# Kernel optimization log

Measured on AMD Instinct MI355X. Metric: run time of the kernel, lower is better.

Reference implementation:

```python
import jax
import jax.numpy as jnp
from jax import lax
import numpy as np

D_MODEL = 1024
BATCH = 16
SEQ = 256
DEPTH = 2
DEC_BATCH = 2
DEC_SEQ = 4096
PAST_LEN = 512

GRID_W = 64
Q_BLOCK = 128
ROPE_THETA = 10000.0
EPS = 1e-6

GQA_HEADS = 8
GQA_KV_HEADS = 2
GQA_REP = GQA_HEADS // GQA_KV_HEADS
GQA_HEAD_DIM = 64
GQA_WIDTH = GQA_HEADS * GQA_HEAD_DIM
GQA_KV_WIDTH = GQA_KV_HEADS * GQA_HEAD_DIM
GLA_HEADS = 4
GLA_DK = 64
GLA_DV = 128
GLA_WIDTH = GLA_HEADS * GLA_DV
GLA_K_WIDTH = GLA_HEADS * GLA_DK
GLA_RANK = 16
GLA_NORMALIZER = 16.0
GLA_CHUNK = 64
MLA_HEADS = 4
MLA_Q_LORA = 256
MLA_KV_LORA = 256
MLA_NOPE_DIM = 64
MLA_ROPE_DIM = 32
MLA_V_DIM = 128
MLA_WIDTH = MLA_HEADS * MLA_V_DIM

IN_SPLITS = (GQA_WIDTH, GQA_KV_WIDTH, GQA_KV_WIDTH, GQA_WIDTH,
             GLA_K_WIDTH, GLA_K_WIDTH, GLA_WIDTH, GLA_WIDTH, GLA_RANK, GLA_RANK,
             MLA_Q_LORA, MLA_KV_LORA, MLA_ROPE_DIM, MLA_WIDTH,
             D_MODEL, D_MODEL, D_MODEL)
N_IN = sum(IN_SPLITS)


def rms_norm(x, g):
    xf = x.astype(jnp.float32)
    y = xf * lax.rsqrt(jnp.mean(xf * xf, axis=-1, keepdims=True) + EPS)
    return (y * g.astype(jnp.float32)).astype(x.dtype)


def rope_1d(x, pos):
    half = x.shape[-1] // 2
    freqs = ROPE_THETA ** (-jnp.arange(half, dtype=jnp.float32) / half)
    ang = pos[:, None] * freqs
    ang = ang.reshape((1, ang.shape[0]) + (1,) * (x.ndim - 3) + (half,))
    cos, sin = jnp.cos(ang), jnp.sin(ang)
    xf = x.astype(jnp.float32)
    x1, x2 = xf[..., :half], xf[..., half:]
    return jnp.concatenate([x1 * cos - x2 * sin, x1 * sin + x2 * cos], axis=-1).astype(x.dtype)


def axial_rope(x, row, col):
    h = x.shape[-1] // 2
    return jnp.concatenate([rope_1d(x[..., :h], row), rope_1d(x[..., h:], col)], axis=-1)


def block_attention(q, k, v):
    b, nq, g, r, dq = q.shape
    dv = v.shape[-1]
    scale = dq ** -0.5
    qb = q.reshape(b, nq // Q_BLOCK, Q_BLOCK, g, r, dq).swapaxes(0, 1)

    def one_block(qi):
        s = jnp.einsum('bqgrd,bkgd->bgrqk', qi, k).astype(jnp.float32) * scale
        p = jax.nn.softmax(s, axis=-1).astype(v.dtype)
        return jnp.einsum('bgrqk,bkgv->bqgrv', p, v)

    o = lax.map(one_block, qb)
    return o.swapaxes(0, 1).reshape(b, nq, g * r, dv)


def gla_chunked(q, k, v, log_a, s0):
    b, n, h, dk = q.shape
    dv = v.shape[-1]
    nc = n // GLA_CHUNK

    def chunks(t):
        return t.astype(jnp.float32).reshape((b, nc, GLA_CHUNK) + t.shape[2:]).swapaxes(0, 1)

    mask = jnp.tril(jnp.ones((GLA_CHUNK, GLA_CHUNK), dtype=bool))[None, :, :, None, None]

    def step(s, inp):
        qc, kc, vc, gc = inp
        cum = jnp.cumsum(gc, axis=1)
        last = cum[:, -1]
        o_inter = jnp.einsum('bchk,bhkv->bchv', qc * jnp.exp(cum), s)
        decay = jnp.exp(jnp.where(mask, cum[:, :, None] - cum[:, None, :], -jnp.inf))
        att = jnp.einsum('bihk,bjhk,bijhk->bhij', qc, kc, decay)
        o_intra = jnp.einsum('bhij,bjhv->bihv', att, vc)
        s_new = jnp.exp(last)[..., None] * s + jnp.einsum(
            'bjhk,bjhv->bhkv', kc * jnp.exp(last[:, None] - cum), vc)
        return s_new, o_inter + o_intra

    s_fin, o = lax.scan(step, s0.astype(jnp.float32), (chunks(q), chunks(k), chunks(v), chunks(log_a)))
    return o.swapaxes(0, 1).reshape(b, n, h, dv), s_fin


def gla_bidirectional(q, k, v, la_f, la_b, s0_f, s0_b):
    flip = lambda t: jnp.flip(t, axis=1)
    o_f, s_f = gla_chunked(q, k, v, la_f, s0_f)
    o_b, s_b = gla_chunked(flip(q), flip(k), flip(v), flip(la_b), s0_b)
    return o_f + flip(o_b), s_f, s_b


def modulation(cond, w, b):
    m = (jax.nn.silu(cond) @ w + b)[..., None, :]
    return jnp.split(m, 3, axis=-1)


def mixer(h, p, pos, cache):
    bsz, n, _ = h.shape
    z = h @ p['w_in']
    offs = [int(i) for i in np.cumsum(IN_SPLITS)[:-1]]
    (qa, ka, va, ga, qg, kg, vg, gg, rf, rb,
     qlat, kvlat, kr, gc, m1, m2, m3) = jnp.split(z, offs, axis=-1)
    is_ctx = cache is None

    qa = rms_norm(qa.reshape(bsz, n, GQA_KV_HEADS, GQA_REP, GQA_HEAD_DIM), p['g_q_norm'])
    ka = rms_norm(ka.reshape(bsz, n, GQA_KV_HEADS, GQA_HEAD_DIM), p['g_k_norm'])
    va = va.reshape(bsz, n, GQA_KV_HEADS, GQA_HEAD_DIM)
    if is_ctx:
        k_all, v_all = ka, va
    else:
        row, col = pos
        qa = axial_rope(qa, row, col)
        k_all = jnp.concatenate([cache['gqa_k'].astype(h.dtype), axial_rope(ka, row, col)], axis=1)
        v_all = jnp.concatenate([cache['gqa_v'].astype(h.dtype), va], axis=1)
    y_a = block_attention(qa, k_all, v_all).reshape(bsz, n, GQA_WIDTH)
    y_a = (y_a * jax.nn.silu(ga)) @ p['w_o_gqa']

    qg = qg.reshape(bsz, n, GLA_HEADS, GLA_DK) * (GLA_DK ** -0.5)
    kg = kg.reshape(bsz, n, GLA_HEADS, GLA_DK)
    vg = vg.reshape(bsz, n, GLA_HEADS, GLA_DV)
    la_f = jax.nn.log_sigmoid((rf @ p['w_gla_decay_fwd'] + p['b_gla_decay_fwd']).astype(jnp.float32))
    la_b = jax.nn.log_sigmoid((rb @ p['w_gla_decay_bwd'] + p['b_gla_decay_bwd']).astype(jnp.float32))
    la_f = la_f.reshape(bsz, n, GLA_HEADS, GLA_DK) / GLA_NORMALIZER
    la_b = la_b.reshape(bsz, n, GLA_HEADS, GLA_DK) / GLA_NORMALIZER
    if is_ctx:
        s0_f = jnp.zeros((bsz, GLA_HEADS, GLA_DK, GLA_DV), jnp.float32)
        s0_b = s0_f
    else:
        s0_f, s0_b = cache['gla_fwd'], cache['gla_bwd']
    o_g, s_f, s_b = gla_bidirectional(qg, kg, vg, la_f, la_b, s0_f, s0_b)
    o_g = rms_norm(o_g.astype(h.dtype), p['g_gla_out']).reshape(bsz, n, GLA_WIDTH)
    y_b = (o_g * jax.nn.silu(gg)) @ p['w_o_gla']

    cq = (rms_norm(qlat, p['g_mla_q']) @ p['w_mla_uq']).reshape(bsz, n, MLA_HEADS, MLA_NOPE_DIM + MLA_ROPE_DIM)
    q_nope, q_rope = cq[..., :MLA_NOPE_DIM], cq[..., MLA_NOPE_DIM:]
    ckv = rms_norm(kvlat, p['g_mla_kv'])
    if is_ctx:
        ckv_all, kr_all = ckv, kr
    else:
        q_rope = axial_rope(q_rope, row, col)
        kr_lat = axial_rope(kr[:, :, None, :], row, col)[:, :, 0]
        ckv_all = jnp.concatenate([cache['mla_ckv'].astype(h.dtype), ckv], axis=1)
        kr_all = jnp.concatenate([cache['mla_krope'].astype(h.dtype), kr_lat], axis=1)
    nk = ckv_all.shape[1]
    kv = (ckv_all @ p['w_mla_ukv']).reshape(bsz, nk, MLA_HEADS, MLA_NOPE_DIM + MLA_V_DIM)
    k_nope, v_c = kv[..., :MLA_NOPE_DIM], kv[..., MLA_NOPE_DIM:]
    k_c = jnp.concatenate(
        [k_nope, jnp.broadcast_to(kr_all[:, :, None, :], (bsz, nk, MLA_HEADS, MLA_ROPE_DIM))], axis=-1)
    q_c = jnp.concatenate([q_nope, q_rope], axis=-1)[:, :, :, None, :]
    y_c = block_attention(q_c, k_c, v_c).reshape(bsz, n, MLA_WIDTH)
    y_c = (y_c * jax.nn.silu(gc)) @ p['w_o_mla']

    merged = jax.nn.sigmoid(m1) * y_a + jax.nn.sigmoid(m2) * y_b + jax.nn.sigmoid(m3) * y_c
    out = merged @ p['w_out']
    ctx_tensors = (ka, va, ckv, kr, s_f, s_b) if is_ctx else None
    return out, ctx_tensors


def setup_inputs(seed: int = 0) -> dict:
    key = jax.random.key(seed)
    keys = iter(jax.random.split(key, 40))
    L, D = DEPTH, D_MODEL

    def nrm(shape, scale):
        return jax.random.normal(next(keys), shape, jnp.float32) * scale

    return {
        'x_prompt': nrm((BATCH, SEQ, D), 1.0),
        'x_sample': nrm((DEC_BATCH, DEC_SEQ, D), 1.0),
        'cache_gqa_k': nrm((DEC_BATCH, DEPTH, PAST_LEN, GQA_KV_HEADS, GQA_HEAD_DIM), 1.0),
        'cache_gqa_v': nrm((DEC_BATCH, DEPTH, PAST_LEN, GQA_KV_HEADS, GQA_HEAD_DIM), 1.0),
        'cache_mla_ckv': nrm((DEC_BATCH, DEPTH, PAST_LEN, MLA_KV_LORA), 1.0),
        'cache_mla_krope': nrm((DEC_BATCH, DEPTH, PAST_LEN, MLA_ROPE_DIM), 1.0),
        'state_gla_fwd': nrm((DEC_BATCH, DEPTH, GLA_HEADS, GLA_DK, GLA_DV), 0.5),
        'state_gla_bwd': nrm((DEC_BATCH, DEPTH, GLA_HEADS, GLA_DK, GLA_DV), 0.5),
        'c': nrm((DEC_BATCH, D), 1.0),
        'c_ctx': nrm((D,), 1.0),
        'w_mod': nrm((L, D, 3 * D), 0.5 * D ** -0.5),
        'b_mod': nrm((L, 3 * D), 0.02),
        'g_pre': 1.0 + nrm((L, D), 0.02),
        'g_post': 1.0 + nrm((L, D), 0.02),
        'w_in': nrm((L, D, N_IN), D ** -0.5),
        'g_q_norm': 1.0 + nrm((L, GQA_HEAD_DIM), 0.02),
        'g_k_norm': 1.0 + nrm((L, GQA_HEAD_DIM), 0.02),
        'w_gla_decay_fwd': nrm((L, GLA_RANK, GLA_K_WIDTH), GLA_RANK ** -0.5),
        'b_gla_decay_fwd': nrm((L, GLA_K_WIDTH), 0.1),
        'w_gla_decay_bwd': nrm((L, GLA_RANK, GLA_K_WIDTH), GLA_RANK ** -0.5),
        'b_gla_decay_bwd': nrm((L, GLA_K_WIDTH), 0.1),
        'g_gla_out': 1.0 + nrm((L, GLA_DV), 0.02),
        'g_mla_q': 1.0 + nrm((L, MLA_Q_LORA), 0.02),
        'g_mla_kv': 1.0 + nrm((L, MLA_KV_LORA), 0.02),
        'w_mla_uq': nrm((L, MLA_Q_LORA, MLA_HEADS * (MLA_NOPE_DIM + MLA_ROPE_DIM)), MLA_Q_LORA ** -0.5),
        'w_mla_ukv': nrm((L, MLA_KV_LORA, MLA_HEADS * (MLA_NOPE_DIM + MLA_V_DIM)), MLA_KV_LORA ** -0.5),
        'w_o_gqa': nrm((L, GQA_WIDTH, D), GQA_WIDTH ** -0.5),
        'w_o_gla': nrm((L, GLA_WIDTH, D), GLA_WIDTH ** -0.5),
        'w_o_mla': nrm((L, MLA_WIDTH, D), MLA_WIDTH ** -0.5),
        'w_out': nrm((L, D, D), D ** -0.5),
    }

# ... rest of the reference not shown
```

## Files before the change

### kernel.hip

```cpp
#include <hip/hip_runtime.h>
#include <hip/hip_cooperative_groups.h>
#include <cstdio>
namespace cg = cooperative_groups;

typedef unsigned short bfr;
typedef __attribute__((ext_vector_type(8))) short bf16x8;
typedef __attribute__((ext_vector_type(4))) float f32x4;
typedef __attribute__((ext_vector_type(4))) unsigned u32x4;
typedef __attribute__((ext_vector_type(2))) unsigned u32x2;

#define NROWS 12288
#define NCTX 4096
#define ZLD 6976
#define LDT 72
#define SMEM_SHORTS (4 * 128 * LDT)

#define C_QA 0
#define C_KA 512
#define C_VA 640
#define C_GA 768
#define C_QG 1280
#define C_KG 1536
#define C_VG 1792
#define C_GG 2304
// ... 1195 lines not shown
      gla_att(wid, g, l15, Qe, Ke, Att);
    }
    __syncthreads();
    {
      bf16x8 aa[2], qa[2];
#pragma unroll
      for (int kk = 0; kk < 2; kk++) {
        aa[kk] = *(const bf16x8*)(Att + (16 * wid + l15) * LDT + kk * 32 + g * 8);
        qa[kk] = *(const bf16x8*)(Qe + (16 * wid + l15) * LDT + kk * 32 + g * 8);
      }
#pragma unroll
      for (int nv = 0; nv < NVT; nv++) {
        f32x4 oc = (f32x4){0.f, 0.f, 0.f, 0.f};
#pragma unroll
        for (int kk = 0; kk < 2; kk++) {
          bf16x8 vb = *(const bf16x8*)(Vt + (16 * nv + l15) * LDT + kk * 32 + g * 8);
          oc = mfma16(aa[kk], vb, oc);
          bf16x8 sb = *(const bf16x8*)(St + (16 * nv + l15) * LDT + kk * 32 + g * 8);
          oc = mfma16(qa[kk], sb, oc);
        }
#pragma unroll
        for (int r = 0; r < 4; r++) {
          int i = 16 * wid + 4 * g + r;
          int tok = dir ? (N - 1 - (c * 64 + i)) : (c * 64 + i);
          OG[(long)(rowbase + tok) * 512 + h * 128 + vs0 + 16 * nv + l15] = f2bf(oc[r]);
        }
      }
    }
    __syncthreads();
#pragma unroll
    for (int mv = 0; mv < NVT; mv++) {
      st[mv] = stn[mv];
#pragma unroll
      for (int r = 0; r < 4; r++) St[(16 * mv + 4 * g + r) * LDT + 16 * wid + l15] = f2bf(st[mv][r]);
    }
  }
  __syncthreads();
  if (!lat) {
    float* so = p.out + (dir ? O_SB : O_SF) + ((long)((seq * 2 + l) * 4 + h)) * 8192 + (long)(16 * wid + l15) * 128 + vs0;
#pragma unroll
    for (int mv = 0; mv < NVT; mv++)
      *(float4*)(so + 16 * mv + 4 * g) = make_float4(st[mv][0], st[mv][1], st[mv][2], st[mv][3]);
  }
}

__device__ __forceinline__ void phase_mla_up(const Params& p, int l, bfr* sm) {
  bfr* Z = (bfr*)(p.ws + WS_Z);
  const float* rope = (const float*)(p.ws + WS_ROPE);
  const int lane = TIDX & 63, wid = TIDX >> 6, wr = wid >> 1, wc = wid & 1;
  const int g = lane >> 4;
  for (int t = blockIdx.x; t < 288 + 624 + 1024; t += gridDim.x) {
    if (t >= 912) {
      int i = t - 912;
      gla_prep_item(p, l, i >> 9, (i >> 7) & 3, (i >> 6) & 1, i & 63, sm);
      continue;
    }
    f32x4 acc[4][4];
#pragma unroll
    for (int a = 0; a < 4; a++)
#pragma unroll
      for (int b = 0; b < 4; b++) acc[a][b] = (f32x4){0.f, 0.f, 0.f, 0.f};
    if (t < 288) {
      int tn = t % 3, tm = t / 3;
      gemm128k64<4, true>((const bfr*)(p.ws + WS_WUQ) + (long)tn * 128 * 256, 256, 128, Z + (long)tm * 128 * ZLD + C_QL, ZLD, 256,
                    acc, sm);
      bfr* CQ = (bfr*)(p.ws + WS_CQ);
      const float qs = 0.10206207261596577f * 1.4426950408889634f;
#pragma unroll
      for (int pi = 0; pi < 4; pi++) {
        int nb = tn * 128 + wr * 64 + pi * 16;
        int wb = nb % 96;
        bool ropet = wb >= 64;
        int part = (wb - 64) >> 4;
#pragma unroll
        for (int qi = 0; qi < 4; qi++) {
          int tok = tm * 128 + wc * 64 + qi * 16 + (lane & 15);
          float y[4] = {acc[pi][qi][0], acc[pi][qi][1], acc[pi][qi][2], acc[pi][qi][3]};
          if (ropet) {
            bool lat = tok >= NCTX;
            int tl = (tok - NCTX) & 4095;
            int pos = part ? (tl & 63) : (tl >> 6);
            bool hi = (g & 2) != 0;
            int i0 = (g & 1) * 4;
#pragma unroll
            for (int r = 0; r < 4; r++) {
              float yp = __shfl_xor(y[r], 32);
              float c = rope[2048 + pos * 8 + i0 + r], s = rope[2560 + pos * 8 + i0 + r];
              float yr = hi ? (yp * s + y[r] * c) : (y[r] * c - yp * s);
              y[r] = lat ? yr : y[r];
            }
          }
          u32x2 o;
          o.x = pack2(y[0] * qs, y[1] * qs);
          o.y = pack2(y[2] * qs, y[3] * qs);
          *(u32x2*)(CQ + (long)tok * 384 + nb + g * 4) = o;
        }
      }
    } else {
      int t2 = t - 288;
      int tn = t2 % 6, tm = t2 / 6;
      const bfr* Q;
      long ldq;
      long kbase, vbase;
      int nk, key0;
      if (tm < 32) {
        Q = Z + (long)tm * 128 * ZLD + C_KV;
        ldq = ZLD;
        int s = tm >> 1;
        key0 = (tm & 1) * 128;
        nk = 256;
        kbase = (long)s * (4 * 256 * 64);
        vbase = (long)s * 131072;
      } else {
        int r = (tm - 32) * 128;
        int b = r / 4608, within = r % 4608;
        key0 = within;
        nk = 4608;
        kbase = 16l * (4 * 256 * 64) + (long)b * (4 * 4608 * 64);
        vbase = 16l * 131072 + (long)b * (4 * 128 * 4608);
        if (within < 512) {
          Q = (const bfr*)(p.ws + WS_CKVC) + (long)(b * 512 + within) * 256;
          ldq = 256;
        } else {
          Q = Z + (long)(NCTX + b * 4096 + within - 512) * ZLD + C_KV;
          ldq = ZLD;
        }
      }
      gemm128k64<4, true>((const bfr*)(p.ws + WS_WUKV) + (long)tn * 128 * 256, 256, 128, Q, ldq, 256, acc, sm);
      bfr* KN = (bfr*)(p.ws + WS_KNOPE);
      bfr* VTC = (bfr*)(p.ws + WS_VTC);
#pragma unroll
      for (int pi = 0; pi < 4; pi++) {
        int n0 = tn * 128 + wr * 64 + pi * 16 + g * 4;
        int head = n0 / 192, w = n0 % 192;
#pragma unroll
        for (int qi = 0; qi < 4; qi++) {
          int key = key0 + wc * 64 + qi * 16 + (lane & 15);
          if (w < 64) {
            u32x2 o;
            o.x = pack2(acc[pi][qi][0], acc[pi][qi][1]);
            o.y = pack2(acc[pi][qi][2], acc[pi][qi][3]);
            *(u32x2*)(KN + kbase + ((long)head * nk + key) * 64 + w) = o;
          } else {
#pragma unroll
            for (int r = 0; r < 4; r++)
              VTC[vbase + ((long)head * 128 + (w - 64) + r) * nk + key] = f2bf(acc[pi][qi][r]);
          }
        }
      }
    }
  }
}

template <int DQ, int DV, bool MLA, int NQB, bool DMA, int TP>
__device__ __forceinline__ void attn_item(const Params& p, int seq, int head, int qoff, bfr* sm, int dry) {
  constexpr int KLD = DQ + 8;
  constexpr int KSZ = DMA ? (MLA ? 6144 : 4096) : 64 * KLD;
  constexpr int VSZ = DMA ? DV * 64 : DV * LDT;
  constexpr int BUF = KSZ + VSZ;
  constexpr int NKK = DQ / 32;
  constexpr int NDV = DV / 16;
  constexpr int NVL = DV / 32;
  const int tid = TIDX, lane = tid & 63, wid = tid >> 6, g = lane >> 4, l15 = lane & 15;
  bfr* Z = (bfr*)(p.ws + WS_Z);
  const int sK = 2 * (l15 >> 2) + ((l15 >> 1) & 1), sR = ((l15 >> 3) & 1) * 2, sV = l15 >> 1;
  auto kaddr = [&](const bfr* Ks, int krow, int kk) -> const bfr* {
    if (DMA) return (kk < 2) ? (Ks + krow * 64 + (((kk * 4 + g) ^ sK) * 8)) : (Ks + 4096 + krow * 32 + ((g ^ sR) * 8));
    return Ks + krow * KLD + kk * 32 + g * 8;
  };
  auto vaddr = [&](const bfr* Vs, int d, int sx) -> const bfr* {
    if (DMA) return Vs + (d * 16 + l15) * 64 + (((sx * 4 + g) ^ sV) * 8);
    return Vs + (d * 16 + l15) * LDT + sx * 32 + g * 8;
  };
  const bool lat = seq >= 16;
  const int b = seq - 16;
  const int nk = lat ? 4608 : 256;
  const int rowbase = lat ? NCTX + b * 4096 : seq * 256;
  const int nkt = nk >> 6;

  bf16x8 qf[NQB][NKK];
#pragma unroll
  for (int qb = 0; qb < NQB; qb++) {
    int qrow = rowbase + qoff + wid * (16 * NQB) + qb * 16 + l15;
    const bfr* qp = MLA ? ((const bfr*)(p.ws + WS_CQ) + (long)qrow * 384 + head * 96) : (Z + (long)qrow * ZLD + C_QA + head * 64);
#pragma unroll
    for (int kk = 0; kk < NKK; kk++) qf[qb][kk] = *(const bf16x8*)(qp + kk * 32 + g * 8);
  }

  u32x4 rk[TP][2], rkr[TP], rv[TP][NVL];
  auto prefetch = [&](int pi) {
#pragma unroll
   for (int u = 0; u < TP; u++) {
    int k0 = (pi * TP + u) * 64;
    bool cache = lat && (k0 < 512);
    int tokrow0 = lat ? (NCTX + b * 4096 + k0 - 512) : (seq * 256 + k0);
    if (!MLA) {
      int kvh = head >> 2;
#pragma unroll
      for (int i = 0; i < 2; i++) {
        int c = tid + 256 * i;
        int kr_ = c >> 3, ch = c & 7;
        const bfr* src = cache ? ((const bfr*)(p.ws + WS_KCA) + (long)(b * 512 + k0 + kr_) * 128 + kvh * 64 + ch * 8)
                               : (Z + (long)(tokrow0 + kr_) * ZLD + C_KA + kvh * 64 + ch * 8);
        rk[u][i] = *(const u32x4*)src;
      }
      long vb = lat ? (16l * 32768 + (long)b * (2 * 64 * 4608)) : ((long)seq * 32768);
#pragma unroll
      for (int i = 0; i < NVL; i++) {
        int c = tid + 256 * i;
        int dv = c >> 3, ch = c & 7;
        rv[u][i] = *(const u32x4*)((const bfr*)(p.ws + WS_VTA) + vb + (long)(kvh * 64 + dv) * nk + k0 + ch * 8);
      }
    } else {
      long kb = lat ? (16l * (4 * 256 * 64) + (long)b * (4 * 4608 * 64)) : ((long)seq * (4 * 256 * 64));
#pragma unroll
      for (int i = 0; i < 2; i++) {
        int c = tid + 256 * i;
        int kr_ = c >> 3, ch = c & 7;
        rk[u][i] = *(const u32x4*)((const bfr*)(p.ws + WS_KNOPE) + kb + ((long)head * nk + k0 + kr_) * 64 + ch * 8);
      }
      {
        int kr_ = tid >> 2, ch = tid & 3;
        const bfr* src = cache ? ((const bfr*)(p.ws + WS_KRC) + (long)(b * 512 + k0 + kr_) * 32 + ch * 8)
                               : (Z + (long)(tokrow0 + kr_) * ZLD + C_KR + ch * 8);
        rkr[u] = *(const u32x4*)src;
      }
      long vb = lat ? (16l * 131072 + (long)b * (4 * 128 * 4608)) : ((long)seq * 131072);
#pragma unroll
      for (int i = 0; i < NVL; i++) {
        int c = tid + 256 * i;
        int dv = c >> 3, ch = c & 7;
        rv[u][i] = *(const u32x4*)((const bfr*)(p.ws + WS_VTC) + vb + (long)(head * 128 + dv) * nk + k0 + ch * 8);
      }
    }
   }
  };

  f32x4 o[NQB][NDV];
#pragma unroll
  for (int qb = 0; qb < NQB; qb++)
#pragma unroll
    for (int d = 0; d < NDV; d++) o[qb][d] = (f32x4){0.f, 0.f, 0.f, 0.f};
  float mrun[NQB];
  f32x4 lacc[NQB];
#pragma unroll
  for (int qb = 0; qb < NQB; qb++) { mrun[qb] = 0.f; lacc[qb] = (f32x4){0.f, 0.f, 0.f, 0.f}; }
  const bf16x8 ones = (bf16x8){(short)0x3F80, (short)0x3F80, (short)0x3F80, (short)0x3F80, (short)0x3F80, (short)0x3F80, (short)0x3F80, (short)0x3F80};

  auto dma_issue = [&](int pi, bfr* stg0) {
#pragma unroll
   for (int u = 0; u < TP; u++) {
    bfr* stg = stg0 + u * BUF;
    const int k0 = (pi * TP + u) * 64;
    const bool cache = lat && (k0 < 512);
    const int tokrow0 = lat ? (NCTX + b * 4096 + k0 - 512) : (seq * 256 + k0);
    const int cK = (tid & 7) ^ (((tid >> 6) & 3) * 2 + ((tid >> 4) & 1));
    const int cV = (tid & 7) ^ ((tid >> 4) & 7);
    if (MLA) {
      const long kb = lat ? (16l * (4 * 256 * 64) + (long)b * (4 * 4608 * 64)) : ((long)seq * (4 * 256 * 64));
      const long vb = lat ? (16l * 131072 + (long)b * (4 * 128 * 4608)) : ((long)seq * 131072);
#pragma unroll
      for (int i = 0; i < 2; i++)
        glds16((const bfr*)(p.ws + WS_KNOPE) + kb + ((long)head * nk + k0 + i * 32 + (tid >> 3)) * 64 + cK * 8, stg + i * 2048 + tid * 8);
      {
        const int row = tid >> 2, c = (tid & 3) ^ (((tid >> 6) & 1) * 2);
        const bfr* src = cache ? ((const bfr*)(p.ws + WS_KRC) + (long)(b * 512 + k0 + row) * 32 + c * 8)
                               : (Z + (long)(tokrow0 + row) * ZLD + C_KR + c * 8);
        glds16(src, stg + 4096 + tid * 8);
      }
#pragma unroll
      for (int i = 0; i < 4; i++)
        glds16((const bfr*)(p.ws + WS_VTC) + vb + (long)(head * 128 + i * 32 + (tid >> 3)) * nk + k0 + cV * 8, stg + 6144 + i * 2048 + tid * 8);
    } else {
      const int kvh = head >> 2;
      const long vb = lat ? (16l * 32768 + (long)b * (2 * 64 * 4608)) : ((long)seq * 32768);
#pragma unroll
      for (int i = 0; i < 2; i++) {
        const int row = i * 32 + (tid >> 3);
        const bfr* src = cache ? ((const bfr*)(p.ws + WS_KCA) + (long)(b * 512 + k0 + row) * 128 + kvh * 64 + cK * 8)
                               : (Z + (long)(tokrow0 + row) * ZLD + C_KA + kvh * 64 + cK * 8);
        glds16(src, stg + i * 2048 + tid * 8);
      }
#pragma unroll
      for (int i = 0; i < 2; i++)
        glds16((const bfr*)(p.ws + WS_VTA) + vb + (long)(kvh * 64 + i * 32 + (tid >> 3)) * nk + k0 + cV * 8, stg + 4096 + i * 2048 + tid * 8);
    }
   }
  };
  if (DMA) dma_issue(0, sm); else prefetch(0);
  const int np = nkt / TP;
  for (int pi = 0; pi < np; pi++) {
    bfr* base = sm + (pi & 1) * (TP * BUF);
    if (DMA) {
      asm volatile("s_waitcnt vmcnt(0)" ::: "memory");
      __syncthreads();
      if (pi + 1 < np) dma_issue(pi + 1, sm + ((pi + 1) & 1) * (TP * BUF));
    } else {
#pragma unroll
      for (int u = 0; u < TP; u++) {
        bfr* Ks = base + u * BUF;
        bfr* Vs = Ks + KSZ;
#pragma unroll
        for (int i = 0; i < 2; i++) {
          int c = tid + 256 * i;
          *(u32x4*)(Ks + (c >> 3) * KLD + (c & 7) * 8) = rk[u][i];
        }
        if (MLA) *(u32x4*)(Ks + (tid >> 2) * KLD + 64 + (tid & 3) * 8) = rkr[u];
#pragma unroll
        for (int i = 0; i < NVL; i++) {
          int c = tid + 256 * i;
          *(u32x4*)(Vs + (c >> 3) * LDT + (c & 7) * 8) = rv[u][i];
        }
      }
      __syncthreads();
      if (pi + 1 < np) prefetch(pi + 1);
    }
    f32x4 sa[TP][NQB][4];
#pragma unroll
   for (int u = 0; u < TP; u++) {
    const bfr* Ks = base + u * BUF;
    bf16x8 kfr[4][NKK];
#pragma unroll
    for (int t = 0; t < 2; t++) {
      int krow = 32 * (t >> 1) + 8 * (l15 >> 2) + 4 * (t & 1) + (l15 & 3);
#pragma unroll
      for (int kk = 0; kk < NKK; kk++) kfr[t][kk] = *(const bf16x8*)kaddr(Ks, krow, kk);
    }
#pragma unroll
    for (int t = 0; t < 4; t++) {
#pragma unroll
      for (int qb = 0; qb < NQB; qb++) sa[u][qb][t] = (f32x4){-mrun[qb], -mrun[qb], -mrun[qb], -mrun[qb]};
      if (t + 2 < 4) {
        int krow = 32 * ((t + 2) >> 1) + 8 * (l15 >> 2) + 4 * ((t + 2) & 1) + (l15 & 3);
#pragma unroll
        for (int kk = 0; kk < NKK; kk++) kfr[t + 2][kk] = *(const bf16x8*)kaddr(Ks, krow, kk);
      }
#pragma unroll
      for (int kk = 0; kk < NKK; kk++) {
#pragma unroll
        for (int qb = 0; qb < NQB; qb++) sa[u][qb][t] = mfma16(kfr[t][kk], qf[qb][kk], sa[u][qb][t]);
      }
    }
   }
#pragma unroll
   for (int u = 0; u < TP; u++) {
    const bfr* Vs = base + u * BUF + KSZ;
    const int kt = pi * TP + u;
    bf16x8 vfr[4][2];
#pragma unroll
    for (int d = 0; d < 4; d++)
#pragma unroll
      for (int sx = 0; sx < 2; sx++) vfr[d][sx] = *(const bf16x8*)vaddr(Vs, d, sx);
    bf16x8 pf[NQB][2];
#pragma unroll
    for (int qb = 0; qb < NQB; qb++) {
      float mt = sa[u][qb][0][0];
#pragma unroll
      for (int t = 0; t < 4; t++)
#pragma unroll
        for (int r = 0; r < 4; r++) mt = fmaxf(mt, sa[u][qb][t][r]);
      const bool first = (kt == 0);
      if (first || __builtin_amdgcn_ballot_w64(mt > 8.f) != 0ull) {
        mt = fmaxf(mt, __shfl_xor(mt, 16));
        mt = fmaxf(mt, __shfl_xor(mt, 32));
        const bool need = first || mt > 8.f;
        const float dm = need ? mt : 0.f;
        const float alpha = first ? 1.f : __builtin_amdgcn_exp2f(-dm);
        mrun[qb] += dm;
        lacc[qb] *= alpha;
#pragma unroll
        for (int d = 0; d < NDV; d++) o[qb][d] *= alpha;
#pragma unroll
        for (int u2 = 0; u2 < TP; u2++)
          if (u2 >= u) {
#pragma unroll
            for (int t = 0; t < 4; t++) sa[u2][qb][t] -= dm;
          }
      }
#pragma unroll
      for (int t = 0; t < 4; t++)
#pragma unroll
        for (int r = 0; r < 4; r++) sa[u][qb][t][r] = __builtin_amdgcn_exp2f(sa[u][qb][t][r]);
#pragma unroll
      for (int sx = 0; sx < 2; sx++) {
        u32x4 uu;
        uu.x = pack2(sa[u][qb][2 * sx][0], sa[u][qb][2 * sx][1]);
        uu.y = pack2(sa[u][qb][2 * sx][2], sa[u][qb][2 * sx][3]);
        uu.z = pack2(sa[u][qb][2 * sx + 1][0], sa[u][qb][2 * sx + 1][1]);
        uu.w = pack2(sa[u][qb][2 * sx + 1][2], sa[u][qb][2 * sx + 1][3]);
        pf[qb][sx] = *(bf16x8*)&uu;
      }
    }
#pragma unroll
    for (int d = 0; d < NDV; d++) {
#pragma unroll
      for (int sx = 0; sx < 2; sx++) {
#pragma unroll
        for (int qb = 0; qb < NQB; qb++) o[qb][d] = mfma16(vfr[d & 3][sx], pf[qb][sx], o[qb][d]);
      }
      if (d + 4 < NDV) {
#pragma unroll
        for (int sx = 0; sx < 2; sx++)
          vfr[d & 3][sx] = *(const bf16x8*)vaddr(Vs, d + 4, sx);
      }
    }
#pragma unroll
    for (int sx = 0; sx < 2; sx++) {
#pragma unroll
      for (int qb = 0; qb < NQB; qb++) lacc[qb] = mfma16(ones, pf[qb][sx], lacc[qb]);
    }
   }
  }
  __syncthreads();
#pragma unroll
  for (int qb = 0; qb < NQB; qb++) {
    float inv = 1.f / lacc[qb][0];
    int qrow = rowbase + qoff + wid * (16 * NQB) + qb * 16 + l15;
    bfr* gp = Z + (long)qrow * ZLD + (MLA ? C_GC : C_GA) + head * DV + g * 4;
#pragma unroll
    for (int d = 0; d < NDV; d++) {
      u32x2 gr = *(const u32x2*)(gp + d * 16);
      float y0 = o[qb][d][0] * inv * siluf(lo16(gr.x));
      float y1 = o[qb][d][1] * inv * siluf(hi16(gr.x));
      float y2 = o[qb][d][2] * inv * siluf(lo16(gr.y));
      float y3 = o[qb][d][3] * inv * siluf(hi16(gr.y));
      u32x2 ov;
      ov.x = pack2(y0, y1);
      ov.y = pack2(y2, y3);
      if (!dry) *(u32x2*)(gp + d * 16) = ov;
    }
  }
}

__device__ __forceinline__ void phase_mixers(const Params& p, int l, bfr* sm, int* s_item, int dry) {
  unsigned* ctr = (unsigned*)(p.ws + WS_CTR) + (2 + l + 2 * dry) * 128;
  auto cnt = [](int) { return 184; };
  int q = (int)xcc_id(), tried = 0;
  for (;;) {
    if (TIDX == 0) {
      unsigned first = atomicAdd(ctr + q * 16, 1u);
      *s_item = xq_take(ctr, q, tried, first, cnt);
    }
    __syncthreads();
    const int it = *s_item;
    __syncthreads();
    if (it < 0) break;
    const int x = it >> 20, j = it & 0xfffff;
    int kind, a0, a1, a2, a3 = 0;
    if (j < 4) {
      int idx = x * 4 + j;
      kind = 3; a0 = idx >> 4; a1 = (idx >> 2) & 3; a2 = (idx >> 1) & 1; a3 = idx & 1;
    } else if (j < 36) {
      kind = 1; a0 = 16 + (x >> 2); a1 = x & 3; a2 = (j - 4) * 128;
    } else if (j < 96) {
      int i = j - 36;
      kind = 2; a0 = 16 + (x >> 2); a1 = ((x >> 1) & 1) * 4 + (x & 1) * 2 + (i >> 5); a2 = (i & 31) * 128;
    } else if (j < 104) {
      int k = j - 96;
      int i = 60 + (k >> 1);
      kind = 4; a0 = 16 + (x >> 2); a1 = ((x >> 1) & 1) * 4 + (x & 1) * 2 + (i >> 5); a2 = (i & 31) * 128 + (k & 1) * 64;
    } else if (j < 136) {
      int i = j - 104;
      kind = 0; a0 = 2 * x + (i >> 4); a1 = (i >> 2) & 3; a2 = (i >> 1) & 1; a3 = i & 1;
    } else if (j < 152) {
      int i = j - 136;
      kind = 1; a0 = 2 * x + (i >> 3); a1 = (i >> 1) & 3; a2 = (i & 1) * 128;
    } else {
      int i = j - 152;
      kind = 2; a0 = 2 * x + (i >> 4); a1 = (i >> 1) & 7; a2 = (i & 1) * 128;
    }
#ifdef PROBE_MIXKIND
    if (dry && ((PROBE_MIXKIND == 1) != (kind == 0 || kind == 3))) continue;
#endif
    if (kind == 0) gla_item<64>(p, l, a0, a1, a2, a3, sm);
    else if (kind == 3) gla_chain_item(p, l, a0, a1, a2, a3, sm);
    else if (kind == 1) attn_item<96, 128, true, 2, true, 1>(p, a0, a1, a2, sm, dry);
    else if (kind == 2) attn_item<64, 64, false, 2, true, 2>(p, a0, a1, a2, sm, dry);
    else attn_item<64, 64, false, 1, true, 2>(p, a0, a1, a2, sm, dry);
  }
}

__device__ __forceinline__ void phase_gla_out(const Params& p, int l) {
  const int lane = TIDX & 63;
  bfr* Z = (bfr*)(p.ws + WS_Z);
  const bfr* OF = (const bfr*)(p.ws + WS_R1);
  const bfr* OB = OF + (long)NROWS * 512;
  for (int row = blockIdx.x * 4 + (TIDX >> 6); row < NROWS; row += gridDim.x * 4) {
    float a[8], c[8], gt[8];
    unpack8(*(const u32x4*)(OF + (long)row * 512 + lane * 8), a);
    unpack8(*(const u32x4*)(OB + (long)row * 512 + lane * 8), c);
    bfr* gp = Z + (long)row * ZLD + C_GG + lane * 8;
    unpack8(*(const u32x4*)gp, gt);
    float ss = 0.f;
#pragma unroll
    for (int e = 0; e < 8; e++) {
      a[e] = bf2f(f2bf(a[e] + c[e]));
      ss += a[e] * a[e];
    }
    ss += __shfl_xor(ss, 1); ss += __shfl_xor(ss, 2); ss += __shfl_xor(ss, 4); ss += __shfl_xor(ss, 8);
    float rs = rsqrtf(ss * (1.f / 128.f) + 1e-6f);
    const float* gg = p.in[21] + l * 128 + (lane & 15) * 8;
#pragma unroll
    for (int e = 0; e < 8; e++) a[e] = a[e] * rs * gg[e] * siluf(gt[e]);
    *(u32x4*)gp = pack8(a);
  }
}

template <int NQ>
__device__ __forceinline__ void merge_tile(const Params& p, bfr* sm, int tn, int tok0) {
  constexpr int STG = 8192 + 2048 * NQ;
  bfr* Z = (bfr*)(p.ws + WS_Z);
  bfr* MG = (bfr*)(p.ws + WS_R1);
  const int tid = TIDX;
  const int lane = tid & 63, wid = tid >> 6, wr = wid >> 1, wc = wid & 1, g = lane >> 4, l15 = lane & 15;
  f32x4 totl[4][NQ];
#pragma unroll
  for (int a = 0; a < 4; a++)
#pragma unroll
    for (int b = 0; b < NQ; b++) totl[a][b] = (f32x4){0.f, 0.f, 0.f, 0.f};
#pragma unroll 1
  for (int seg = 0; seg < 3; seg++) {
    f32x4 acc[4][NQ];
#pragma unroll
    for (int a = 0; a < 4; a++)
#pragma unroll
      for (int b = 0; b < NQ; b++) acc[a][b] = (f32x4){0.f, 0.f, 0.f, 0.f};
    int ycol = seg == 0 ? C_GA : (seg == 1 ? C_GG : C_GC);
    int mcol = C_M1 + seg * 1024;
    const bfr* W = (const bfr*)(p.ws + WS_WOA + (unsigned long)seg * 1048576ul) + (long)tn * 128 * 512;
    gemm128k64<NQ, false, true>(W, 512, 128, Z + (long)tok0 * ZLD + ycol, ZLD, 512, acc, sm,
                                Z + (long)tok0 * ZLD + mcol + tn * 128, ZLD);
    const bfr* gt = sm;
#pragma unroll
    for (int pi = 0; pi < 4; pi++) {
      const int nl = wr * 64 + pi * 16 + g * 4;
#pragma unroll
      for (int qi = 0; qi < NQ; qi++) {
        const int tl = wc * 16 * NQ + qi * 16 + l15;
        u32x2 mr = *(const u32x2*)(gt + tl * 128 + (((nl >> 3) ^ (tl & 15)) * 8) + (nl & 4));
        totl[pi][qi][0] += sigmf(lo16(mr.x)) * acc[pi][qi][0];
        totl[pi][qi][1] += sigmf(hi16(mr.x)) * acc[pi][qi][1];
        totl[pi][qi][2] += sigmf(lo16(mr.y)) * acc[pi][qi][2];
        totl[pi][qi][3] += sigmf(hi16(mr.y)) * acc[pi][qi][3];
      }
    }
    __syncthreads();
  }
#pragma unroll
  for (int pi = 0; pi < 4; pi++)
#pragma unroll
    for (int qi = 0; qi < NQ; qi++) {
      u32x2 o;
      o.x = pack2(totl[pi][qi][0], totl[pi][qi][1]);
      o.y = pack2(totl[pi][qi][2], totl[pi][qi][3]);
      *(u32x2*)(sm + (wc * 16 * NQ + qi * 16 + l15) * 136 + wr * 64 + pi * 16 + g * 4) = o;
    }
  __syncthreads();
#pragma unroll
  for (int i = 0; i < 2 * NQ; i++) {
    int c = tid + 256 * i;
    int row = c >> 4, c16 = c & 15;
    *(u32x4*)(MG + (long)(tok0 + row) * 1024 + tn * 128 + c16 * 8) = *(const u32x4*)(sm + row * 136 + c16 * 8);
  }
  __syncthreads();
}

__device__ __forceinline__ void phase_merge(const Params& p, bfr* sm) {
  for (int t = blockIdx.x; t < 1024; t += gridDim.x) {
    if (t < 512) {
      merge_tile<4>(p, sm, t & 7, (t >> 3) * 128);
    } else {
      int u = t - 512;
      int full = 512 + (u >> 1);
      merge_tile<2>(p, sm, full & 7, (full >> 3) * 128 + (u & 1) * 64);
    }
  }
}

template <int NQ>
__device__ __forceinline__ void outproj_tile(const Params& p, bfr* sm, int tn, int tok0) {
  const bfr* MG = (const bfr*)(p.ws + WS_R1);
  float* OUT = (float*)(p.ws + WS_Z);
  const int tid = TIDX;
  const int lane = tid & 63, wid = tid >> 6, wr = wid >> 1, wc = wid & 1, g = lane >> 4, l15 = lane & 15;
  f32x4 acc[4][NQ];
#pragma unroll
  for (int a = 0; a < 4; a++)
#pragma unroll
    for (int b = 0; b < NQ; b++) acc[a][b] = (f32x4){0.f, 0.f, 0.f, 0.f};
  gemm128k64<NQ, true>((const bfr*)(p.ws + WS_WOUT) + (long)tn * 128 * 1024, 1024, 128, MG + (long)tok0 * 1024, 1024, 1024, acc, sm);
  float* smf = (float*)sm;
#pragma unroll
  for (int pi = 0; pi < 4; pi++)
#pragma unroll
    for (int qi = 0; qi < NQ; qi++)
      *(f32x4*)(smf + (wc * 16 * NQ + qi * 16 + l15) * 132 + wr * 64 + pi * 16 + g * 4) = acc[pi][qi];
  __syncthreads();
#pragma unroll
  for (int i = 0; i < 4 * NQ; i++) {
    int c = tid + 256 * i;
    int row = c >> 5, c16 = c & 31;
    *(f32x4*)(OUT + (long)(tok0 + row) * 1024 + tn * 128 + c16 * 4) = *(const f32x4*)(smf + row * 132 + c16 * 4);
  }
  __syncthreads();
}
__device__ __forceinline__ void phase_outproj(const Params& p, bfr* sm) {
  for (int t = blockIdx.x; t < 1024; t += gridDim.x) {
    if (t < 512) {
      outproj_tile<4>(p, sm, t & 7, (t >> 3) * 128);
    } else {
      int u = t - 512;
      int full = 512 + (u >> 1);
      outproj_tile<2>(p, sm, full & 7, (full >> 3) * 128 + (u & 1) * 64);
    }
  }
}

__device__ __forceinline__ void phase_post(const Params& p, int l) {
  const int lane = TIDX & 63;
  const float* mod = (const float*)(p.ws + WS_MOD);
  const float* OUT = (const float*)(p.ws + WS_Z);
  bfr* H = (bfr*)(p.ws + WS_R1);
  for (int row = blockIdx.x * 4 + (TIDX >> 6); row < NROWS; row += gridDim.x * 4) {
    const float* x = (l == 0) ? xrow(p, row) : (p.out + (long)row * 1024);
    const float* md = mod + (l * 3 + row_cond(row)) * 3072;
    float4 v[4];
    float ss = 0.f;
#pragma unroll
    for (int i = 0; i < 4; i++) {
// ... 163 lines not shown
```

Baseline: 1.395 ms.

## Software-pipeline MLA attention: compute next tile's QK while doing softmax·V

Adds a look-ahead path for the MLA attention item. It splits K and V DMA issues across two staging buffers and computes QK scores for tile j+1 before the softmax and PV of tile j, so MFMA work overlaps with exp and LDS latency. The existing QK and softmax/PV bodies are factored into lambdas that both paths share. The cost is more live score registers and a second barrier per iteration, which could lower occupancy or cause spills.

```diff
diff --git a/kernel.hip b/kernel.hip
--- a/kernel.hip
+++ b/kernel.hip
@@ -1371,7 +1371,7 @@
   }
 }
 
-template <int DQ, int DV, bool MLA, int NQB, bool DMA, int TP>
+template <int DQ, int DV, bool MLA, int NQB, bool DMA, int TP, bool LA = false>
 __device__ __forceinline__ void attn_item(const Params& p, int seq, int head, int qoff, bfr* sm, int dry) {
   constexpr int KLD = DQ + 8;
   constexpr int KSZ = DMA ? (MLA ? 6144 : 4096) : 64 * KLD;
@@ -1466,7 +1466,7 @@
   for (int qb = 0; qb < NQB; qb++) { mrun[qb] = 0.f; lacc[qb] = (f32x4){0.f, 0.f, 0.f, 0.f}; }
   const bf16x8 ones = (bf16x8){(short)0x3F80, (short)0x3F80, (short)0x3F80, (short)0x3F80, (short)0x3F80, (short)0x3F80, (short)0x3F80, (short)0x3F80};
 
-  auto dma_issue = [&](int pi, bfr* stg0) {
+  auto dma_issue = [&](int pi, bfr* stg0, bool doK = true, bool doV = true) {
 #pragma unroll
    for (int u = 0; u < TP; u++) {
     bfr* stg = stg0 + u * BUF;
@@ -1478,18 +1478,20 @@
     if (MLA) {
       const long kb = lat ? (16l * (4 * 256 * 64) + (long)b * (4 * 4608 * 64)) : ((long)seq * (4 * 256 * 64));
       const long vb = lat ? (16l * 131072 + (long)b * (4 * 128 * 4608)) : ((long)seq * 131072);
-#pragma unroll
-      for (int i = 0; i < 2; i++)
-        glds16((const bfr*)(p.ws + WS_KNOPE) + kb + ((long)head * nk + k0 + i * 32 + (tid >> 3)) * 64 + cK * 8, stg + i * 2048 + tid * 8);
-      {
+      if (doK) {
+#pragma unroll
+        for (int i = 0; i < 2; i++)
+          glds16((const bfr*)(p.ws + WS_KNOPE) + kb + ((long)head * nk + k0 + i * 32 + (tid >> 3)) * 64 + cK * 8, stg + i * 2048 + tid * 8);
         const int row = tid >> 2, c = (tid & 3) ^ (((tid >> 6) & 1) * 2);
         const bfr* src = cache ? ((const bfr*)(p.ws + WS_KRC) + (long)(b * 512 + k0 + row) * 32 + c * 8)
                                : (Z + (long)(tokrow0 + row) * ZLD + C_KR + c * 8);
         glds16(src, stg + 4096 + tid * 8);
       }
-#pragma unroll
-      for (int i = 0; i < 4; i++)
-        glds16((const bfr*)(p.ws + WS_VTC) + vb + (long)(head * 128 + i * 32 + (tid >> 3)) * nk + k0 + cV * 8, stg + 6144 + i * 2048 + tid * 8);
+      if (doV) {
+#pragma unroll
+        for (int i = 0; i < 4; i++)
+          glds16((const bfr*)(p.ws + WS_VTC) + vb + (long)(head * 128 + i * 32 + (tid >> 3)) * nk + k0 + cV * 8, stg + 6144 + i * 2048 + tid * 8);
+      }
     } else {
       const int kvh = head >> 2;
       const long vb = lat ? (16l * 32768 + (long)b * (2 * 64 * 4608)) : ((long)seq * 32768);
@@ -1506,6 +1508,124 @@
     }
    }
   };
+  auto qk = [&](const bfr* Ks, f32x4 (&sq)[NQB][4]) {
+    bf16x8 kfr[4][NKK];
+#pragma unroll
+    for (int t = 0; t < 2; t++) {
+      int krow = 32 * (t >> 1) + 8 * (l15 >> 2) + 4 * (t & 1) + (l15 & 3);
+#pragma unroll
+      for (int kk = 0; kk < NKK; kk++) kfr[t][kk] = *(const bf16x8*)kaddr(Ks, krow, kk);
+    }
+#pragma unroll
+    for (int t = 0; t < 4; t++) {
+#pragma unroll
+      for (int qb = 0; qb < NQB; qb++) sq[qb][t] = (f32x4){-mrun[qb], -mrun[qb], -mrun[qb], -mrun[qb]};
+      if (t + 2 < 4) {
+        int krow = 32 * ((t + 2) >> 1) + 8 * (l15 >> 2) + 4 * ((t + 2) & 1) + (l15 & 3);
+#pragma unroll
+        for (int kk = 0; kk < NKK; kk++) kfr[t + 2][kk] = *(const bf16x8*)kaddr(Ks, krow, kk);
+      }
+#pragma unroll
+      for (int kk = 0; kk < NKK; kk++) {
+#pragma unroll
+        for (int qb = 0; qb < NQB; qb++) sq[qb][t] = mfma16(kfr[t][kk], qf[qb][kk], sq[qb][t]);
+      }
+    }
+  };
+  auto smpv = [&](const bfr* Vs, bool first, f32x4 (&sc)[NQB][4], f32x4 (*later)[NQB][4], int nlater) {
+    bf16x8 vfr[4][2];
+#pragma unroll
+    for (int d = 0; d < 4; d++)
+#pragma unroll
+      for (int sx = 0; sx < 2; sx++) vfr[d][sx] = *(const bf16x8*)vaddr(Vs, d, sx);
+    bf16x8 pf[NQB][2];
+#pragma unroll
+    for (int qb = 0; qb < NQB; qb++) {
+      float mt = sc[qb][0][0];
+#pragma unroll
+      for (int t = 0; t < 4; t++)
+#pragma unroll
+        for (int r = 0; r < 4; r++) mt = fmaxf(mt, sc[qb][t][r]);
+      if (first || __builtin_amdgcn_ballot_w64(mt > 8.f) != 0ull) {
+        mt = fmaxf(mt, __shfl_xor(mt, 16));
+        mt = fmaxf(mt, __shfl_xor(mt, 32));
+        const bool need = first || mt > 8.f;
+        const float dm = need ? mt : 0.f;
+        const float alpha = first ? 1.f : __builtin_amdgcn_exp2f(-dm);
+        mrun[qb] += dm;
+        lacc[qb] *= alpha;
+#pragma unroll
+        for (int d = 0; d < NDV; d++) o[qb][d] *= alpha;
+#pragma unroll
+        for (int t = 0; t < 4; t++) sc[qb][t] -= dm;
+#pragma unroll
+        for (int u2 = 0; u2 < 2; u2++)
+          if (u2 < nlater) {
+#pragma unroll
+            for (int t = 0; t < 4; t++) later[u2][qb][t] -= dm;
+          }
+      }
+#pragma unroll
+      for (int t = 0; t < 4; t++)
+#pragma unroll
+        for (int r = 0; r < 4; r++) sc[qb][t][r] = __builtin_amdgcn_exp2f(sc[qb][t][r]);
+#pragma unroll
+      for (int sx = 0; sx < 2; sx++) {
+        u32x4 uu;
+        uu.x = pack2(sc[qb][2 * sx][0], sc[qb][2 * sx][1]);
+        uu.y = pack2(sc[qb][2 * sx][2], sc[qb][2 * sx][3]);
+        uu.z = pack2(sc[qb][2 * sx + 1][0], sc[qb][2 * sx + 1][1]);
+        uu.w = pack2(sc[qb][2 * sx + 1][2], sc[qb][2 * sx + 1][3]);
+        pf[qb][sx] = *(bf16x8*)&uu;
+      }
+    }
+#pragma unroll
+    for (int d = 0; d < NDV; d++) {
+#pragma unroll
+      for (int sx = 0; sx < 2; sx++) {
+#pragma unroll
+        for (int qb = 0; qb < NQB; qb++) o[qb][d] = mfma16(vfr[d & 3][sx], pf[qb][sx], o[qb][d]);
+      }
+      if (d + 4 < NDV) {
+#pragma unroll
+        for (int sx = 0; sx < 2; sx++) vfr[d & 3][sx] = *(const bf16x8*)vaddr(Vs, d + 4, sx);
+      }
+    }
+#pragma unroll
+    for (int sx = 0; sx < 2; sx++) {
+#pragma unroll
+      for (int qb = 0; qb < NQB; qb++) lacc[qb] = mfma16(ones, pf[qb][sx], lacc[qb]);
+    }
+  };
+
+  if (LA) {
+    bfr* st0 = sm;
+    bfr* st1 = sm + BUF;
+    dma_issue(0, st0, true, true);
+    if (nkt > 1) dma_issue(1, st1, true, false);
+    asm volatile("s_waitcnt vmcnt(0)" ::: "memory");
+    __syncthreads();
+    f32x4 scur[1][NQB][4], snext[1][NQB][4];
+    qk(st0, scur[0]);
+    __syncthreads();
+    for (int j = 0; j < nkt; j++) {
+      bfr* sj = (j & 1) ? st1 : st0;
+      bfr* sn = (j & 1) ? st0 : st1;
+      if (j + 1 < nkt) dma_issue(j + 1, sn, false, true);
+      if (j + 2 < nkt) dma_issue(j + 2, sj, true, false);
+      const bool more = (j + 1 < nkt);
+      if (more) qk(sn, snext[0]);
+      smpv(sj + KSZ, j == 0, scur[0], snext, more ? 1 : 0);
+      if (more) {
+#pragma unroll
+        for (int qb = 0; qb < NQB; qb++)
+#pragma unroll
+          for (int t = 0; t < 4; t++) scur[0][qb][t] = snext[0][qb][t];
+      }
+      asm volatile("s_waitcnt vmcnt(0)" ::: "memory");
+      __syncthreads();
+    }
+  } else {
   if (DMA) dma_issue(0, sm); else prefetch(0);
   const int np = nkt / TP;
   for (int pi = 0; pi < np; pi++) {
@@ -1536,99 +1656,10 @@
     }
     f32x4 sa[TP][NQB][4];
 #pragma unroll
-   for (int u = 0; u < TP; u++) {
-    const bfr* Ks = base + u * BUF;
-    bf16x8 kfr[4][NKK];
-#pragma unroll
-    for (int t = 0; t < 2; t++) {
-      int krow = 32 * (t >> 1) + 8 * (l15 >> 2) + 4 * (t & 1) + (l15 & 3);
-#pragma unroll
-      for (int kk = 0; kk < NKK; kk++) kfr[t][kk] = *(const bf16x8*)kaddr(Ks, krow, kk);
-    }
-#pragma unroll
-    for (int t = 0; t < 4; t++) {
-#pragma unroll
-      for (int qb = 0; qb < NQB; qb++) sa[u][qb][t] = (f32x4){-mrun[qb], -mrun[qb], -mrun[qb], -mrun[qb]};
-      if (t + 2 < 4) {
-        int krow = 32 * ((t + 2) >> 1) + 8 * (l15 >> 2) + 4 * ((t + 2) & 1) + (l15 & 3);
-#pragma unroll
-        for (int kk = 0; kk < NKK; kk++) kfr[t + 2][kk] = *(const bf16x8*)kaddr(Ks, krow, kk);
-      }
-#pragma unroll
-      for (int kk = 0; kk < NKK; kk++) {
-#pragma unroll
-        for (int qb = 0; qb < NQB; qb++) sa[u][qb][t] = mfma16(kfr[t][kk], qf[qb][kk], sa[u][qb][t]);
-      }
-    }
-   }
-#pragma unroll
-   for (int u = 0; u < TP; u++) {
-    const bfr* Vs = base + u * BUF + KSZ;
-    const int kt = pi * TP + u;
-    bf16x8 vfr[4][2];
-#pragma unroll
-    for (int d = 0; d < 4; d++)
-#pragma unroll
-      for (int sx = 0; sx < 2; sx++) vfr[d][sx] = *(const bf16x8*)vaddr(Vs, d, sx);
-    bf16x8 pf[NQB][2];
-#pragma unroll
-    for (int qb = 0; qb < NQB; qb++) {
-      float mt = sa[u][qb][0][0];
-#pragma unroll
-      for (int t = 0; t < 4; t++)
-#pragma unroll
-        for (int r = 0; r < 4; r++) mt = fmaxf(mt, sa[u][qb][t][r]);
-      const bool first = (kt == 0);
-      if (first || __builtin_amdgcn_ballot_w64(mt > 8.f) != 0ull) {
-        mt = fmaxf(mt, __shfl_xor(mt, 16));
-        mt = fmaxf(mt, __shfl_xor(mt, 32));
-        const bool need = first || mt > 8.f;
-        const float dm = need ? mt : 0.f;
-        const float alpha = first ? 1.f : __builtin_amdgcn_exp2f(-dm);
-        mrun[qb] += dm;
-        lacc[qb] *= alpha;
-#pragma unroll
-        for (int d = 0; d < NDV; d++) o[qb][d] *= alpha;
-#pragma unroll
-        for (int u2 = 0; u2 < TP; u2++)
-          if (u2 >= u) {
-#pragma unroll
-            for (int t = 0; t < 4; t++) sa[u2][qb][t] -= dm;
-          }
-      }
-#pragma unroll
-      for (int t = 0; t < 4; t++)
-#pragma unroll
-        for (int r = 0; r < 4; r++) sa[u][qb][t][r] = __builtin_amdgcn_exp2f(sa[u][qb][t][r]);
-#pragma unroll
-      for (int sx = 0; sx < 2; sx++) {
-        u32x4 uu;
-        uu.x = pack2(sa[u][qb][2 * sx][0], sa[u][qb][2 * sx][1]);
-        uu.y = pack2(sa[u][qb][2 * sx][2], sa[u][qb][2 * sx][3]);
-        uu.z = pack2(sa[u][qb][2 * sx + 1][0], sa[u][qb][2 * sx + 1][1]);
-        uu.w = pack2(sa[u][qb][2 * sx + 1][2], sa[u][qb][2 * sx + 1][3]);
-        pf[qb][sx] = *(bf16x8*)&uu;
-      }
-    }
-#pragma unroll
-    for (int d = 0; d < NDV; d++) {
-#pragma unroll
-      for (int sx = 0; sx < 2; sx++) {
-#pragma unroll
-        for (int qb = 0; qb < NQB; qb++) o[qb][d] = mfma16(vfr[d & 3][sx], pf[qb][sx], o[qb][d]);
-      }
-      if (d + 4 < NDV) {
-#pragma unroll
-        for (int sx = 0; sx < 2; sx++)
-          vfr[d & 3][sx] = *(const bf16x8*)vaddr(Vs, d + 4, sx);
-      }
-    }
-#pragma unroll
-    for (int sx = 0; sx < 2; sx++) {
-#pragma unroll
-      for (int qb = 0; qb < NQB; qb++) lacc[qb] = mfma16(ones, pf[qb][sx], lacc[qb]);
-    }
-   }
+    for (int u = 0; u < TP; u++) qk(base + u * BUF, sa[u]);
+#pragma unroll
+    for (int u = 0; u < TP; u++) smpv(base + u * BUF + KSZ, pi * TP + u == 0, sa[u], &sa[(u + 1 < TP) ? u + 1 : u], TP - 1 - u);
+  }
   }
   __syncthreads();
 #pragma unroll
@@ -1693,7 +1724,7 @@
 #endif
     if (kind == 0) gla_item<64>(p, l, a0, a1, a2, a3, sm);
     else if (kind == 3) gla_chain_item(p, l, a0, a1, a2, a3, sm);
-    else if (kind == 1) attn_item<96, 128, true, 2, true, 1>(p, a0, a1, a2, sm, dry);
+    else if (kind == 1) attn_item<96, 128, true, 2, true, 1, true>(p, a0, a1, a2, sm, dry);
     else if (kind == 2) attn_item<64, 64, false, 2, true, 2>(p, a0, a1, a2, sm, dry);
     else attn_item<64, 64, false, 1, true, 2>(p, a0, a1, a2, sm, dry);
   }
```

Result: no change. 1.384 ms (-0.8%).
